# Performance work log

Hardware: AMD Instinct MI355X
Metric: run time of the kernel (lower is better)

The kernel has to match this reference:

```python
"""Hybrid streaming encoder trunk: one inference step for two request groups that share weights.

Each of DEPTH layers is
  h  = RMSNorm(x)
  P  = h @ w_in                                  one combined input projection, columns partitioned:
       [conv x_in | conv B | conv C | rwkv r | rwkv k | rwkv v | decay lora-in | icl-rate lora-in |
        gate lora-in | branch gate (conv) | branch gate (rwkv)]
  conv branch  (LFM2 short conv): u = C * x_in ; y_c = (B * causal_depthwise_conv3(u)) @ w_out_conv
  rwkv branch  (RWKV-7 time mixing): token shift on projected columns, data-dependent decay,
       in-context learning rate a, generalized delta-rule matrix state per head,
       per-head GroupNorm + bonus term, sigmoid low-rank output gate; y_r = (...) @ w_out_rwkv
  x  = x + (sigmoid(gate_c) * y_c + sigmoid(gate_r) * y_r) @ w_o
  x  = x + relu(RMSNorm(x) @ w_up)^2 @ w_down
followed by one final RMSNorm.

Inputs:
  x_prompt   (BATCH, SEQ, D_MODEL)          first chunks of new streams (no history)
  x_sample   (DEC_BATCH, DEC_SEQ, D_MODEL)  next frames of running streams
  cache_conv (DEPTH, DEC_BATCH, CONV_WIDTH-1, D_CONV)   last 2 conv input rows (u = C * x_in)
  state_shift(DEPTH, DEC_BATCH, D_MODEL)                last normalised mixer input row h (token shift)
  state_wkv  (DEPTH, DEC_BATCH, N_RWKV_HEADS, HEAD_DIM, HEAD_DIM)  RWKV-7 state S[value, key]
  followed by the per-layer weights (leading DEPTH axis) and the final norm gain.

Returns the tuple
  (y_prompt        (BATCH, SEQ, D_MODEL),
   y_sample        (DEC_BATCH, DEC_SEQ, D_MODEL),
   new_conv_prompt (DEPTH, BATCH, CONV_WIDTH-1, D_CONV),
   new_shift_prompt(DEPTH, BATCH, D_MODEL),
   new_wkv_prompt  (DEPTH, BATCH, N_RWKV_HEADS, HEAD_DIM, HEAD_DIM),
   new_conv_sample (DEPTH, DEC_BATCH, CONV_WIDTH-1, D_CONV),
   new_shift_sample(DEPTH, DEC_BATCH, D_MODEL),
   new_wkv_sample  (DEPTH, DEC_BATCH, N_RWKV_HEADS, HEAD_DIM, HEAD_DIM))
"""
import math
import jax
import jax.numpy as jnp
from jax import lax

D_MODEL = 2048
BATCH = 4
SEQ = 4096
DEPTH = 4
DEC_BATCH = 16
DEC_SEQ = 64

D_CONV = D_MODEL // 2
D_RWKV = D_MODEL // 2
HEAD_DIM = 64
N_RWKV_HEADS = D_RWKV // HEAD_DIM
CONV_WIDTH = 3
DECAY_LORA = 64
AAA_LORA = 64
GATE_LORA = 128
D_FF = 4 * D_MODEL
RMS_EPS = 1e-6
GN_EPS = 64e-5
DECAY_SCALE = math.exp(-0.5)

OFF_CIN = 0
OFF_CB = OFF_CIN + D_CONV
OFF_CC = OFF_CB + D_CONV
OFF_R = OFF_CC + D_CONV
OFF_K = OFF_R + D_RWKV
OFF_V = OFF_K + D_RWKV
OFF_WL = OFF_V + D_RWKV
OFF_AL = OFF_WL + DECAY_LORA
OFF_GL = OFF_AL + AAA_LORA
OFF_GATE_CONV = OFF_GL + GATE_LORA
OFF_GATE_RWKV = OFF_GATE_CONV + D_MODEL
D_IN = OFF_GATE_RWKV + D_MODEL
D_SHIFT = OFF_GATE_CONV - OFF_R


def rmsnorm(x, g):
    xf = x.astype(jnp.float32)
    out = xf * lax.rsqrt(jnp.mean(xf * xf, axis=-1, keepdims=True) + RMS_EPS) * g.astype(jnp.float32)
    return out.astype(x.dtype)


def wkv_scan(S0, r, w, k, kk, a, v):
    """RWKV-7 per-token recurrence. Inputs (B,T,H,N) float32, S0 (B,H,N,N) [value,key].
    S_t = S_{t-1} diag(w_t) - (S_{t-1} kk_t)(a_t*kk_t)^T + v_t k_t^T ;  y_t = S_t r_t"""
    xs = tuple(jnp.moveaxis(t, 1, 0) for t in (r, w, k, kk, a, v))

    def step(S, inp):
        r_t, w_t, k_t, kk_t, a_t, v_t = inp
        sa = jnp.einsum('bhvk,bhk->bhv', S, kk_t)
        S = (S * w_t[:, :, None, :]
             - sa[..., None] * (kk_t * a_t)[:, :, None, :]
             + v_t[..., None] * k_t[:, :, None, :])
        y = jnp.einsum('bhvk,bhk->bhv', S, r_t)
        return S, y

    S_final, ys = lax.scan(step, S0, xs)
    return jnp.moveaxis(ys, 0, 1), S_final


def layer(x, conv_state, shift_state, wkv_state,
          norm1, w_in, mu_shift, conv_w, w0, w2, a0, a2, g2, k_k, k_a, r_k,
          ln_x_w, ln_x_b, w_out_conv, w_out_rwkv, w_o, norm2, w_up, w_down):
    Bsz, T, _ = x.shape
    h = rmsnorm(x, norm1)
    P = h @ w_in

    c_in = P[..., OFF_CIN:OFF_CB]
    c_b = P[..., OFF_CB:OFF_CC]
    c_c = P[..., OFF_CC:OFF_R]
    u = c_c * c_in
    u_pad = jnp.concatenate([conv_state.astype(u.dtype), u], axis=1)
    conv = sum(conv_w[j] * u_pad[:, j:j + T] for j in range(CONV_WIDTH))
    y_conv = (c_b * conv) @ w_out_conv
    new_conv = u_pad[:, T:]

    p_cur = P[..., OFF_R:OFF_GATE_CONV]
    p_first = shift_state.astype(h.dtype)[:, None, :] @ w_in[:, OFF_R:OFF_GATE_CONV]
    p_prev = jnp.concatenate([p_first, p_cur[:, :-1]], axis=1)
    p_mix = p_cur + mu_shift * (p_prev - p_cur)
    new_shift = h[:, -1]

    r = p_mix[..., OFF_R - OFF_R:OFF_K - OFF_R]
    k = p_mix[..., OFF_K - OFF_R:OFF_V - OFF_R]
    v = p_mix[..., OFF_V - OFF_R:OFF_WL - OFF_R]
    xw = p_mix[..., OFF_WL - OFF_R:OFF_AL - OFF_R]
    xa = p_mix[..., OFF_AL - OFF_R:OFF_GL - OFF_R]
    xg = p_mix[..., OFF_GL - OFF_R:]

    d = (w0 + jnp.tanh(xw) @ w2).astype(jnp.float32)
    w = jnp.exp(-DECAY_SCALE * jax.nn.sigmoid(d))
    a = jax.nn.sigmoid((a0 + xa @ a2).astype(jnp.float32))
    g = jax.nn.sigmoid(xg) @ g2

    heads = lambda t: t.astype(jnp.float32).reshape(Bsz, T, N_RWKV_HEADS, HEAD_DIM)
    rf, kf, vf, wf, af = heads(r), heads(k), heads(v), heads(w), heads(a)
    k_k_h = k_k.astype(jnp.float32).reshape(N_RWKV_HEADS, HEAD_DIM)
    k_a_h = k_a.astype(jnp.float32).reshape(N_RWKV_HEADS, HEAD_DIM)
    kk = kf * k_k_h
    kk = kk / jnp.maximum(jnp.sqrt(jnp.sum(kk * kk, axis=-1, keepdims=True)), 1e-12)
    kf = kf * (1.0 + (af - 1.0) * k_a_h)

    y, S_new = wkv_scan(wkv_state.astype(jnp.float32), rf, wf, kf, kk, af, vf)
    mean = jnp.mean(y, axis=-1, keepdims=True)
    var = jnp.mean(jnp.square(y - mean), axis=-1, keepdims=True)
    yn = ((y - mean) * lax.rsqrt(var + GN_EPS)).reshape(Bsz, T, D_RWKV)
    yn = yn * ln_x_w.astype(jnp.float32) + ln_x_b.astype(jnp.float32)
    bonus = jnp.sum(rf * kf * r_k.astype(jnp.float32), axis=-1, keepdims=True) * vf
    y_r = (yn + bonus.reshape(Bsz, T, D_RWKV)).astype(x.dtype) * g
    y_rwkv = y_r @ w_out_rwkv

    gate_c = jax.nn.sigmoid(P[..., OFF_GATE_CONV:OFF_GATE_RWKV])
    gate_r = jax.nn.sigmoid(P[..., OFF_GATE_RWKV:])
    x = x + (gate_c * y_conv + gate_r * y_rwkv) @ w_o

    h2 = rmsnorm(x, norm2)
    x = x + jnp.square(jax.nn.relu(h2 @ w_up)) @ w_down
    return x, new_conv, new_shift, S_new.astype(wkv_state.dtype)


def trunk(x, conv_states, shift_states, wkv_states,
          norm1, w_in, mu_shift, conv_w, w0, w2, a0, a2, g2, k_k, k_a, r_k,
          ln_x_w, ln_x_b, w_out_conv, w_out_rwkv, w_o, norm2, w_up, w_down, norm_f):
    convs, shifts, wkvs = [], [], []
    for l in range(DEPTH):
        x, c, s, S = layer(x, conv_states[l], shift_states[l], wkv_states[l],
                           norm1[l], w_in[l], mu_shift[l], conv_w[l], w0[l], w2[l], a0[l], a2[l],
                           g2[l], k_k[l], k_a[l], r_k[l], ln_x_w[l], ln_x_b[l], w_out_conv[l],
                           w_out_rwkv[l], w_o[l], norm2[l], w_up[l], w_down[l])
        convs.append(c)
        shifts.append(s)
        wkvs.append(S)
    return rmsnorm(x, norm_f), jnp.stack(convs), jnp.stack(shifts), jnp.stack(wkvs)


def setup_inputs(seed: int = 0) -> dict:
    key = jax.random.key(seed)
    ks = jax.random.split(key, 32)
    nrm = lambda k, shape, s: s * jax.random.normal(k, shape, jnp.float32)
    L = DEPTH
    return {
        "x_prompt": nrm(ks[0], (BATCH, SEQ, D_MODEL), 1.0),
        "x_sample": nrm(ks[1], (DEC_BATCH, DEC_SEQ, D_MODEL), 1.0),
        "cache_conv": nrm(ks[2], (L, DEC_BATCH, CONV_WIDTH - 1, D_CONV), 1.0),
        "state_shift": nrm(ks[3], (L, DEC_BATCH, D_MODEL), 1.0),
        "state_wkv": nrm(ks[4], (L, DEC_BATCH, N_RWKV_HEADS, HEAD_DIM, HEAD_DIM), 0.5),
        "norm1": 1.0 + nrm(ks[5], (L, D_MODEL), 0.02),
        "w_in": nrm(ks[6], (L, D_MODEL, D_IN), D_MODEL ** -0.5),
        "mu_shift": jax.random.uniform(ks[7], (L, D_SHIFT), jnp.float32),
        "conv_w": nrm(ks[8], (L, CONV_WIDTH, D_CONV), CONV_WIDTH ** -0.5),
        "w0": nrm(ks[9], (L, D_RWKV), 0.5),
        "w2": nrm(ks[10], (L, DECAY_LORA, D_RWKV), DECAY_LORA ** -0.5),
        "a0": nrm(ks[11], (L, D_RWKV), 0.1),
        "a2": nrm(ks[12], (L, AAA_LORA, D_RWKV), AAA_LORA ** -0.5),
        "g2": nrm(ks[13], (L, GATE_LORA, D_RWKV), GATE_LORA ** -0.5),
        "k_k": 0.85 + nrm(ks[14], (L, D_RWKV), 0.02),
        "k_a": 1.0 + nrm(ks[15], (L, D_RWKV), 0.02),
        "r_k": nrm(ks[16], (L, N_RWKV_HEADS, HEAD_DIM), 0.1),
        "ln_x_w": 1.0 + nrm(ks[17], (L, D_RWKV), 0.02),
        "ln_x_b": nrm(ks[18], (L, D_RWKV), 0.02),
        "w_out_conv": nrm(ks[19], (L, D_CONV, D_MODEL), D_CONV ** -0.5),
        "w_out_rwkv": nrm(ks[20], (L, D_RWKV, D_MODEL), D_RWKV ** -0.5),
        "w_o": nrm(ks[21], (L, D_MODEL, D_MODEL), D_MODEL ** -0.5),
        "norm2": 1.0 + nrm(ks[22], (L, D_MODEL), 0.02),
        "w_up": nrm(ks[23], (L, D_MODEL, D_FF), D_MODEL ** -0.5),
        "w_down": nrm(ks[24], (L, D_FF, D_MODEL), D_FF ** -0.5),
        "norm_f": 1.0 + nrm(ks[25], (D_MODEL,), 0.02),
    }


def reference(x_prompt, x_sample, cache_conv, state_shift, state_wkv,
              norm1, w_in, mu_shift, conv_w, w0, w2, a0, a2, g2, k_k, k_a, r_k,
              ln_x_w, ln_x_b, w_out_conv, w_out_rwkv, w_o, norm2, w_up, w_down, norm_f):
    dt = x_prompt.dtype
    zero_conv = jnp.zeros((DEPTH, BATCH, CONV_WIDTH - 1, D_CONV), dt)
    zero_shift = jnp.zeros((DEPTH, BATCH, D_MODEL), dt)
    zero_wkv = jnp.zeros((DEPTH, BATCH, N_RWKV_HEADS, HEAD_DIM, HEAD_DIM), state_wkv.dtype)
    y_prompt, conv_p, shift_p, wkv_p = trunk(
        x_prompt, zero_conv, zero_shift, zero_wkv,
        norm1, w_in, mu_shift, conv_w, w0, w2, a0, a2, g2, k_k, k_a, r_k,
        ln_x_w, ln_x_b, w_out_conv, w_out_rwkv, w_o, norm2, w_up, w_down, norm_f)
    y_sample, conv_s, shift_s, wkv_s = trunk(
        x_sample, cache_conv, state_shift, state_wkv,
        norm1, w_in, mu_shift, conv_w, w0, w2, a0, a2, g2, k_k, k_a, r_k,
        ln_x_w, ln_x_b, w_out_conv, w_out_rwkv, w_o, norm2, w_up, w_down, norm_f)
    return (y_prompt, y_sample, conv_p, shift_p, wkv_p, conv_s, shift_s, wkv_s)
```

## Files before the change

### kernel.hip

```cpp
#include <hip/hip_runtime.h>
#include <cstdio>
#include <cstdint>

#ifndef MK_ONE_LAUNCH
#define MK_ONE_LAUNCH 1
#endif

__device__ __forceinline__ int lane_id_asm() { int v; asm volatile("v_mbcnt_lo_u32_b32 %0, -1, 0\n\tv_mbcnt_hi_u32_b32 %0, -1, %0" : "=v"(v)); return v; }

namespace pg8 {
#define PG8_LAS __attribute__((address_space(3)))
#define PG8_GAS __attribute__((address_space(1)))
typedef unsigned short bf16_t;
typedef short bf16x8 __attribute__((ext_vector_type(8)));
typedef float f32x4 __attribute__((ext_vector_type(4)));
typedef unsigned u32x4 __attribute__((ext_vector_type(4)));
typedef unsigned u32x2 __attribute__((ext_vector_type(2)));
constexpr int BM = 256, BK = 64, HALF = 128, HTB = HALF * BK * 2, STAGE_BYTES = 8 * HTB, NXCD = 8;

__host__ __device__ __forceinline__ int lds_byte(int r, int c) { const int st = (r >> 4) * 2 + (c >> 5), rr = r & 15, cc = c & 31, ob = rr * 64 + cc * 2; return st * 1024 + (ob ^ (((ob >> 9) & 1) << 5)); }
__host__ __device__ __forceinline__ void stage_rc(int b, int& R, int& C) { const int st = b / 1024, sb = b % 1024, swz = sb ^ (((sb >> 9) & 1) << 5); R = (st >> 1) * 16 + swz / 64; C = (st & 1) * 32 + (swz % 64) / 2; }
__host__ __device__ __forceinline__ int perm32(int rho) { const int n = rho >> 4, i = rho & 15; return 8 * (i >> 2) + 4 * n + (i & 3); }

struct Unit { int pm, pn, kt0, nkt, ks; };
// ... 408 lines not shown
    v += dppf<0xB1>(v); v += dppf<0x4E>(v); v += dppf<0x141>(v); v += dppf<0x140>(v);
    return (__builtin_bit_cast(float, __builtin_amdgcn_readlane(__builtin_bit_cast(int, v), 0)) + __builtin_bit_cast(float, __builtin_amdgcn_readlane(__builtin_bit_cast(int, v), 16))) +
           (__builtin_bit_cast(float, __builtin_amdgcn_readlane(__builtin_bit_cast(int, v), 32)) + __builtin_bit_cast(float, __builtin_amdgcn_readlane(__builtin_bit_cast(int, v), 48)));
}
__device__ __forceinline__ float sum8(float v) { v += dppf<0xB1>(v); v += dppf<0x4E>(v); v += dppf<0x141>(v); return v; }

__device__ __forceinline__ void p0_transpose_item(const float* W, int K, int N, bf16* WT, LAS float* scr, int item, int lane) {
    const int nblk = N / 32, kb = item / nblk, nb = item % nblk, k0 = 64 * kb, n0 = 32 * nb;
#pragma unroll 8
    for (int i = 0; i < 32; ++i) { const int kk = 2 * i + (lane >> 5); scr[kk * 33 + (lane & 31)] = ((const GAS float*)W)[(size_t)(k0 + kk) * N + n0 + (lane & 31)]; }
    LDS_WAIT(); asm volatile("" ::: "memory");
    const int c = lane & 7;
#pragma unroll
    for (int j = 0; j < 4; ++j) { const int n = (lane >> 3) + 8 * j; const LAS float* s = scr + (8 * c) * 33 + n;
        v4u o; o.x = pk2(s[0 * 33], s[1 * 33]); o.y = pk2(s[2 * 33], s[3 * 33]); o.z = pk2(s[4 * 33], s[5 * 33]); o.w = pk2(s[6 * 33], s[7 * 33]);
        *(GAS v4u*)(WT + (size_t)(n0 + n) * K + k0 + 8 * c) = o; }
    LDS_WAIT(); asm volatile("" ::: "memory");
}

__device__ __forceinline__ void phase_prologue(Frame& F) {
    const kptr_t ka = kargs(); const int lane = lane_id_asm(), tid = F.wave * 64 + lane; (void)tid; (void)ka;
    unsigned char* const ws_ = launder_s(F.ws); float* const out_ = launder_s(F.out); (void)ws_; (void)out_;
    LAS float* scr = (LAS float*)(F.lds + RING_OFF + F.wave * 16384);
    const int gw = F.vcu * NWAVES + F.wave, NGW = F.G * NWAVES;
    constexpr int I_IN = (D / 64) * (DIN / 32), I_OC = (DC / 64) * (D / 32), I_O = (D / 64) * (D / 32), I_UP = (D / 64) * (DFF / 32), I_DN = (DFF / 64) * (D / 32);
    constexpr int PER_L = I_IN + 2 * I_OC + I_O + I_UP + I_DN, NITEMS = NL * PER_L;
    for (int it = gw; it < NITEMS; it += NGW) {
        const int l = it / PER_L; int r = it % PER_L;
        if (r < I_IN) { p0_transpose_item(INP(6) + (size_t)l * D * DIN, D, DIN, (bf16*)(ws_ + WS_WIN + l * SZ_WIN), scr, r, lane); continue; } r -= I_IN;
        if (r < I_OC) { p0_transpose_item(INP(19) + (size_t)l * DC * D, DC, D, (bf16*)(ws_ + WS_WOC + l * SZ_WOC), scr, r, lane); continue; } r -= I_OC;
        if (r < I_OC) { p0_transpose_item(INP(20) + (size_t)l * DC * D, DC, D, (bf16*)(ws_ + WS_WOR + l * SZ_WOC), scr, r, lane); continue; } r -= I_OC;
        if (r < I_O) { p0_transpose_item(INP(21) + (size_t)l * D * D, D, D, (bf16*)(ws_ + WS_WO + l * SZ_WO), scr, r, lane); continue; } r -= I_O;
        if (r < I_UP) { p0_transpose_item(INP(23) + (size_t)l * D * DFF, D, DFF, (bf16*)(ws_ + WS_WUP + l * SZ_WUP), scr, r, lane); continue; } r -= I_UP;
        p0_transpose_item(INP(24) + (size_t)l * DFF * D, DFF, D, (bf16*)(ws_ + WS_WDN + l * SZ_WUP), scr, r, lane);
    }
    const int gt = (F.vcu * NWAVES + F.wave) * 64 + lane, NGT = NGW * 64;
    for (int it = gt; it < NL * 3072 * 32; it += NGT) {
        const int l = it / (3072 * 32), rr = it % (3072 * 32), n = rr >> 5, k0 = (rr & 31) * 8;
        float v[8];
#pragma unroll
        for (int j = 0; j < 8; ++j) { const int k = k0 + j; float x = 0.f;
            if (n < 1024) { if (k < 64) x = ((const GAS float*)INP(10))[((size_t)l * 64 + k) * 1024 + n]; }
            else if (n < 2048) { if (k >= 64 && k < 128) x = ((const GAS float*)INP(12))[((size_t)l * 64 + (k - 64)) * 1024 + (n - 1024)]; }
            else { if (k >= 128) x = ((const GAS float*)INP(13))[((size_t)l * 128 + (k - 128)) * 1024 + (n - 2048)]; }
            v[j] = x; }
        v4u o; o.x = pk2(v[0], v[1]); o.y = pk2(v[2], v[3]); o.z = pk2(v[4], v[5]); o.w = pk2(v[6], v[7]);
        *(GAS v4u*)((bf16*)(ws_ + WS_WLORA + l * SZ_WLORA) + (size_t)n * 256 + k0) = o;
    }
}

__device__ __forceinline__ void unpack8(const v4u w, float (&f)[8]) { f[0] = bf_lo(w.x); f[1] = bf_hi(w.x); f[2] = bf_lo(w.y); f[3] = bf_hi(w.y); f[4] = bf_lo(w.z); f[5] = bf_hi(w.z); f[6] = bf_lo(w.w); f[7] = bf_hi(w.w); }
__device__ __forceinline__ v4u pack8(const float (&f)[8]) { v4u o; o.x = pk2(f[0], f[1]); o.y = pk2(f[2], f[3]); o.z = pk2(f[4], f[5]); o.w = pk2(f[6], f[7]); return o; }
__device__ __forceinline__ void phase_norm(Frame& F, int l, int mode) {
    const kptr_t ka = kargs(); const int lane = lane_id_asm(), tid = F.wave * 64 + lane; (void)tid; (void)ka;
    unsigned char* const ws_ = launder_s(F.ws); float* const out_ = launder_s(F.out); (void)ws_; (void)out_;
    const int gw = F.vcu * NWAVES + F.wave, NGW = F.G * NWAVES;
    GAS bf16* XB = (GAS bf16*)out_; GAS bf16* XS = (GAS bf16*)(ws_ + WS_RKV); GAS bf16* HB = (GAS bf16*)(ws_ + WS_HB);
    const float* gain = (mode == 0) ? INP(5) + (size_t)l * D : (mode == 1) ? INP(22) + (size_t)l * D : INP(25);
    if (mode == 0 && gw < BS) {
        const int j = gw; GAS v2u* o8 = (GAS v2u*)(HB + (size_t)(M + j) * D) + lane;
#pragma unroll
        for (int q = 0; q < 8; ++q) { const f32x4 s = *((const GAS f32x4*)(INP(3) + ((size_t)l * BS + j) * D) + lane + 64 * q); v2u w; w.x = pk2(s.x, s.y); w.y = pk2(s.z, s.w); o8[64 * q] = w; }
    }
    f32x4 g[4][2];
#pragma unroll
    for (int q = 0; q < 4; ++q) { const GAS f32x4* gp = (const GAS f32x4*)(gain + q * 512 + lane * 8); g[q][0] = gp[0]; g[q][1] = gp[1]; }
    const bool from_in = (mode == 0 && l == 0);
    const GAS bf16* XR = (mode == 2) ? XS : XB;
    GAS bf16* XW = (mode == 1 && l == NL - 1) ? XS : XB;
    f32x4 nf[4][2]; v4u nb[4];
#define NORM_LOAD(mm) do { if (from_in) { const float* src_ = ((mm) < MP) ? INP(0) + (size_t)(mm) * D : INP(1) + (size_t)((mm) - MP) * D; \
            _Pragma("unroll") for (int q = 0; q < 4; ++q) { const GAS f32x4* p_ = (const GAS f32x4*)(src_ + q * 512 + lane * 8); nf[q][0] = p_[0]; nf[q][1] = p_[1]; } } \
        else { _Pragma("unroll") for (int q = 0; q < 4; ++q) nb[q] = *(const GAS v4u*)(XR + (size_t)(mm) * D + q * 512 + lane * 8); } } while (0)
    if (gw < M) NORM_LOAD(gw);
    for (int m = gw; m < M; m += NGW) {
        float v[4][8];
        if (from_in) {
#pragma unroll
            for (int q = 0; q < 4; ++q) { v[q][0] = nf[q][0].x; v[q][1] = nf[q][0].y; v[q][2] = nf[q][0].z; v[q][3] = nf[q][0].w; v[q][4] = nf[q][1].x; v[q][5] = nf[q][1].y; v[q][6] = nf[q][1].z; v[q][7] = nf[q][1].w; } }
// ... 28 lines not shown
#pragma unroll
        for (int q = 0; q < 4; ++q) { v[q][0] *= rstd * g[q][0].x; v[q][1] *= rstd * g[q][0].y; v[q][2] *= rstd * g[q][0].z; v[q][3] *= rstd * g[q][0].w; v[q][4] *= rstd * g[q][1].x; v[q][5] *= rstd * g[q][1].y; v[q][6] *= rstd * g[q][1].z; v[q][7] *= rstd * g[q][1].w; }
        if (mode == 2) {
#pragma unroll
            for (int q = 0; q < 4; ++q) { GAS f32x4* o = (GAS f32x4*)(out_ + (size_t)m * D + q * 512 + lane * 8); o[0] = (f32x4){v[q][0], v[q][1], v[q][2], v[q][3]}; o[1] = (f32x4){v[q][4], v[q][5], v[q][6], v[q][7]}; }
            continue; }
#pragma unroll
        for (int q = 0; q < 4; ++q) *(GAS v4u*)(HB + (size_t)m * D + q * 512 + lane * 8) = pack8(v[q]);
        if (mode == 0) {
            float* so = nullptr;
            if (m < MP) { if ((m & (TP - 1)) == TP - 1) so = out_ + O_SHIFTP + ((size_t)l * BP + (m >> 12)) * D; }
            else { const int ms = m - MP; if ((ms & (TS - 1)) == TS - 1) so = out_ + O_SHIFTS + ((size_t)l * BS + (ms >> 6)) * D; }
            if (so) {
#pragma unroll
                for (int q = 0; q < 4; ++q) { GAS f32x4* o = (GAS f32x4*)(so + q * 512 + lane * 8); o[0] = (f32x4){v[q][0], v[q][1], v[q][2], v[q][3]}; o[1] = (f32x4){v[q][4], v[q][5], v[q][6], v[q][7]}; } }
        }
    }
#undef NORM_LOAD
}

__device__ __forceinline__ void phase_mix(Frame& F, int l) {
    const kptr_t ka = kargs(); const int lane = lane_id_asm(), tid = F.wave * 64 + lane; (void)tid; (void)ka;
    unsigned char* const ws_ = launder_s(F.ws); float* const out_ = launder_s(F.out); (void)ws_; (void)out_;
    const int gw = F.vcu * NWAVES + F.wave, NGW = F.G * NWAVES;
    const GAS bf16* P = (const GAS bf16*)(ws_ + WS_PU);
    GAS bf16* ACONV = (GAS bf16*)(ws_ + WS_ACONV); GAS bf16* RKV = (GAS bf16*)(ws_ + WS_RKV); GAS bf16* LL = (GAS bf16*)(ws_ + WS_LL);
    const GAS float* mu = (const GAS float*)(INP(7) + (size_t)l * DSHIFT); const GAS float* cw = (const GAS float*)(INP(8) + (size_t)l * 3 * DC);
    constexpr int NITEM = (M / 8) * 9;
    for (int it = gw; it < NITEM; it += NGW) {
        const int tb = it / 9, ch = it - tb * 9, m0 = tb * 8;
        int b, t0, T; bool samp;
        if (m0 < MP) { b = m0 >> 12; t0 = m0 & (TP - 1); T = TP; samp = false; } else { const int ms = m0 - MP; b = ms >> 6; t0 = ms & (TS - 1); T = TS; samp = true; }
        const GAS bf16* p0 = P + (size_t)m0 * DIN;
        if (ch < 2) {
            const int c = ch * 512 + lane * 8;
            v4u rin[10], rcc[10], rcb[8];
#pragma unroll
            for (int i = 0; i < 10; ++i) if (i >= 2 || t0 > 0) { rin[i] = *(const GAS v4u*)(p0 + (ptrdiff_t)(i - 2) * DIN + c); rcc[i] = *(const GAS v4u*)(p0 + (ptrdiff_t)(i - 2) * DIN + OFF_CC + c); }
#pragma unroll
            for (int i = 0; i < 8; ++i) rcb[i] = *(const GAS v4u*)(p0 + (size_t)i * DIN + OFF_CB + c);
            float w0[8], w1[8], w2[8];
            { const f32x4 a0 = *(const GAS f32x4*)(cw + c), a1 = *(const GAS f32x4*)(cw + c + 4), b0 = *(const GAS f32x4*)(cw + DC + c), b1 = *(const GAS f32x4*)(cw + DC + c + 4), c0 = *(const GAS f32x4*)(cw + 2 * DC + c), c1 = *(const GAS f32x4*)(cw + 2 * DC + c + 4);
              w0[0] = a0.x; w0[1] = a0.y; w0[2] = a0.z; w0[3] = a0.w; w0[4] = a1.x; w0[5] = a1.y; w0[6] = a1.z; w0[7] = a1.w;
              w1[0] = b0.x; w1[1] = b0.y; w1[2] = b0.z; w1[3] = b0.w; w1[4] = b1.x; w1[5] = b1.y; w1[6] = b1.z; w1[7] = b1.w;
              w2[0] = c0.x; w2[1] = c0.y; w2[2] = c0.z; w2[3] = c0.w; w2[4] = c1.x; w2[5] = c1.y; w2[6] = c1.z; w2[7] = c1.w; }
            float um2[8], um1[8];
            if (t0 > 0) { float x[8], y[8]; unpack8(rin[0], x); unpack8(rcc[0], y);
// ... 31 lines not shown
                float prv[8]; unpack8(rc[0], prv);
#pragma unroll
                for (int i = 0; i < 8; ++i) { float cur[8], mx[8]; unpack8(rc[i + 1], cur);
#pragma unroll
                    for (int j = 0; j < 8; ++j) { mx[j] = cur[j] + muv[j] * (prv[j] - cur[j]); prv[j] = cur[j]; }
                    if (ch < 8) *(GAS v4u*)(RKV + (size_t)(m0 + i) * 3072 + cl) = pack8(mx);
                    else { const int q = cl - 3072;
                        if (q < 64) {
#pragma unroll
                            for (int j = 0; j < 8; ++j) mx[j] = tanhf(mx[j]);
                        } else if (q >= 128) {
#pragma unroll
                            for (int j = 0; j < 8; ++j) mx[j] = sigmoidf_(mx[j]);
                        }
                        *(GAS v4u*)(LL + (size_t)(m0 + i) * 256 + q) = pack8(mx); } }
            }
        }
    }
}

__device__ __forceinline__ void phase_zred(Frame& F) {
    const int lane = lane_id_asm();
    unsigned char* const ws_ = launder_s(F.ws);
    const int gw = F.vcu * NWAVES + F.wave, NGW = F.G * NWAVES;
    const GAS bf16* P = (const GAS bf16*)(ws_ + WS_PU); GAS bf16* Z = (GAS bf16*)(ws_ + WS_RKV);
    const GAS bf16* SC_ = (const GAS bf16*)(ws_ + WS_WD); const GAS bf16* SR_ = (const GAS bf16*)(ws_ + WS_AA);
    for (int it = gw; it < MS * 4; it += NGW) {
        const int r = it >> 2, q = it & 3; const size_t m = (size_t)MP + r;
        { const int c = q * 512 + lane * 8;
            float gc[8], gr[8], sc[8], sr[8], o[8];
            const v4u gcw = *(const GAS v4u*)(P + m * DIN + OFF_GC + c), grw = *(const GAS v4u*)(P + m * DIN + OFF_GR + c);
            v4u ca[4], cb[4];
#pragma unroll
            for (int k4 = 0; k4 < 4; ++k4) { const size_t off = ((size_t)k4 * MS + r) * D + c; ca[k4] = *(const GAS v4u*)(SC_ + off); cb[k4] = *(const GAS v4u*)(SR_ + off); }
            unpack8(gcw, gc); unpack8(grw, gr);
#pragma unroll
            for (int j = 0; j < 8; ++j) { sc[j] = 0.f; sr[j] = 0.f; }
#pragma unroll
            for (int k4 = 0; k4 < 4; ++k4) { float pa[8], pb[8]; unpack8(ca[k4], pa); unpack8(cb[k4], pb);
#pragma unroll
                for (int j = 0; j < 8; ++j) { sc[j] += pa[j]; sr[j] += pb[j]; } }
#pragma unroll
            for (int j = 0; j < 8; ++j) o[j] = sigmoidf_(gc[j]) * sc[j] + sigmoidf_(gr[j]) * sr[j];
            *(GAS v4u*)(Z + m * D + c) = pack8(o); }
    }
}

// ... 116 lines not shown
                const int c0 = 16 * w + 4 * fq;
                f32x4 rhs;
                if (w < 4) { const v2u qv = *(const LAS v2u*)(QK + (16 * i + fr) * CP + c0); rhs = (f32x4){bf_lo(qv.x), bf_hi(qv.x), bf_lo(qv.y), bf_hi(qv.y)}; }
                else rhs = *(const LAS f32x4*)(XF + (16 * i + fr) * XP + c0 - 64);
                rhs = rhs - acc;
#pragma unroll
                for (int r = 0; r < 4; ++r) ACCT[(c0 + r) * ATP + fr] = (bf16)f2bf(rhs[r]);
                asm volatile("" ::: "memory");
                const bf16x8 ta = *(const LAS bf16x8*)(TBt + (16 * i + fr) * TBP + 8 * fq), tb = *(const LAS bf16x8*)(ACCT + (16 * w + fr) * ATP + 8 * fq);
                const f32x4 o = mma16(ta, tb, (f32x4){0.f, 0.f, 0.f, 0.f});
                *(LAS v2u*)(PT + (16 * w + fr) * CP + 16 * i + 4 * fq) = pack4(o);
                asm volatile("" ::: "memory");
            }
        }
        lds_barrier();
        {   STAGE_LANE; bf16x8 aRK[2], aRB[2], aPT[2], aVT[2], aU0[2];
#pragma unroll
            for (int ks = 0; ks < 2; ++ks) { aRK[ks] = frag(ARK, tm, ks, lane); aRB[ks] = frag(ARB, tm, ks, lane); aPT[ks] = frag(PT, tm, ks, lane); aVT[ks] = frag(VT, tm, ks, lane); aU0[ks] = frag(U0T, tm, ks, lane); }
#pragma unroll
            for (int q = 0; q < 2; ++q) { const int tn = tn0 + q; const f32x4 z = {0.f, 0.f, 0.f, 0.f};
                f32x4 y0a = z, y0b = z, qh = z, mc = z, nca = z, ncb = z;
#pragma unroll
                for (int ks = 0; ks < 2; ++ks) { const bf16x8 bVT = frag(VT, tn, ks, lane), bU0 = frag(U0T, tn, ks, lane), bPT = frag(PT, tn, ks, lane), bBH = frag(BHT, tn, ks, lane), bKH = frag(KHT, tn, ks, lane);
                    y0a = mma16(bVT, aRK[ks], y0a); y0b = mma16(bU0, aRB[ks], y0b); qh = mma16(bPT, aRB[ks], qh); mc = mma16(bBH, aPT[ks], mc); nca = mma16(bKH, aVT[ks], nca); ncb = mma16(bBH, aU0[ks], ncb); }
                const int row = 16 * tm + fr, c0 = 16 * tn + 4 * fq; const size_t mrow = (size_t)(m0 + row);
                *(GAS v2u*)(RKV + mrow * 3072 + h * 64 + c0) = pack4(y0a - y0b);
                { const v2u rt = *(const LAS v2u*)(RT + row * CP + c0); const f32x4 rtf = {bf_lo(rt.x), bf_hi(rt.x), bf_lo(rt.y), bf_hi(rt.y)};
                  *(GAS v2u*)(RKV + mrow * 3072 + 1024 + h * 64 + c0) = pack4(rtf - qh); }
                { const float wc = WC[row]; f32x4 d;
#pragma unroll
                  for (int r = 0; r < 4; ++r) d[r] = ((c0 + r == row) ? wc : 0.f) - mc[r];
                  *(GAS v2u*)((GAS bf16*)WD + mrow * 2048 + h * 128 + c0) = pack4(d); }
                *(GAS v2u*)(AA + mrow * DC + h * 64 + c0) = pack4(nca - ncb); }
        }
        lds_barrier();
    }
}

__device__ __forceinline__ void phase_scan2(Frame& F, int l) {
    const kptr_t ka = kargs(); const int lane = lane_id_asm(), tid = F.wave * 64 + lane; (void)ka;
    unsigned char* const ws_ = launder_s(F.ws); float* const out_ = launder_s(F.out);
    constexpr int MPI = 80, SPI = 68;
    LAS float* MB = launder_l((LAS float*)(F.lds + RING_OFF));
    LAS float* NB = MB + 2 * 64 * MPI;
    LAS float* SR = NB + 2 * 1024;
    const GAS bf16* WDb = (const GAS bf16*)(ws_ + WS_WD); const GAS bf16* AAb = (const GAS bf16*)(ws_ + WS_AA); GAS bf16* SC = (GAS bf16*)(ws_ + WS_HB);
    const int G = F.G, w = F.wave, fr = lane & 15, fq = lane >> 4;
    const int mrow = tid >> 3, mc8 = (tid & 7) * 8;
    constexpr int NPI = BP * NH * 4, NSI = BS * NH * 4;
    for (int item = (int)blockIdx.x; item < NPI + NSI; item += G) {
        const bool samp = item >= NPI; const int q = samp ? item - NPI : item, seq = q >> 2, rq = q & 3, b = seq >> 4, h = seq & 15;
        const int nch = samp ? 1 : TP / 64, cidx0 = samp ? BP * NH * 64 + seq : seq * 64, m0 = samp ? MP + b * TS : b * TP;
        {   const int r = tid >> 5, jp = tid & 31; float s0 = 0.f, s1 = 0.f;
            if (samp) { const GAS float* sp = (const GAS float*)(INP(4) + ((((size_t)l * BS + b) * NH + h) * HD + rq * 16 + r) * HD + 2 * jp); s0 = sp[0]; s1 = sp[1]; }
            SR[r * SPI + 2 * jp] = s0; SR[r * SPI + 2 * jp + 1] = s1; }
        v4u am, an, bm, bn, cm, cn, dm, dn;
#define S2_LOAD(st, M_, N_) do { if ((st) < nch) { const size_t mb_ = (size_t)(m0 + (st) * 64); \
            M_ = *(const GAS v4u*)(WDb + (mb_ + mrow) * 2048 + h * 128 + mc8); \
            if (tid < 128) N_ = *(const GAS v4u*)(AAb + (mb_ + rq * 16 + mrow) * DC + h * 64 + mc8); } } while (0)
#define S2_STORE(buf, M_, N_) do { LAS float* mp_ = MB + (buf) * 64 * MPI + mrow * MPI + mc8; \
            *(LAS f32x4*)mp_ = (f32x4){bf_lo(M_.x), bf_hi(M_.x), bf_lo(M_.y), bf_hi(M_.y)}; *(LAS f32x4*)(mp_ + 4) = (f32x4){bf_lo(M_.z), bf_hi(M_.z), bf_lo(M_.w), bf_hi(M_.w)}; \
            if (tid < 128) { LAS float* np_ = NB + (buf) * 1024 + mrow * 64 + mc8; \
                *(LAS f32x4*)np_ = (f32x4){bf_lo(N_.x), bf_hi(N_.x), bf_lo(N_.y), bf_hi(N_.y)}; *(LAS f32x4*)(np_ + 4) = (f32x4){bf_lo(N_.z), bf_hi(N_.z), bf_lo(N_.w), bf_hi(N_.w)}; } } while (0)
        S2_LOAD(0, am, an); S2_LOAD(1, bm, bn); S2_LOAD(2, cm, cn); S2_LOAD(3, dm, dn);
        S2_STORE(0, am, an);
        S2_LOAD(4, am, an);
        lds_barrier();
        f32x4 sD;
#pragma unroll
        for (int r = 0; r < 4; ++r) sD[r] = (w < 4) ? SR[(4 * fq + r) * SPI + 16 * w + fr] : 0.f;
#define S2_STEP(c, M_, N_) do { \
            if ((c) + 1 < nch) S2_STORE(((c) + 1) & 1, M_, N_); \
            S2_LOAD((c) + 5, M_, N_); \
            if (w < 4) { GAS bf16* scp = SC + ((size_t)(cidx0 + (c)) * 64 + rq * 16 + 4 * fq) * 64 + 16 * w + fr; \
                _Pragma("unroll") for (int r = 0; r < 4; ++r) scp[r * 64] = (bf16)f2bf(sD[r]); \
                const LAS float* Mc = MB + ((c) & 1) * 64 * MPI; const LAS float* Nc = NB + ((c) & 1) * 1024; \
                f32x4 acc; _Pragma("unroll") for (int r = 0; r < 4; ++r) acc[r] = Nc[(4 * fq + r) * 64 + 16 * w + fr]; \
                _Pragma("unroll") for (int kk = 0; kk < 16; ++kk) acc = __builtin_amdgcn_mfma_f32_16x16x4f32(SR[fr * SPI + 4 * kk + fq], Mc[(4 * kk + fq) * MPI + 16 * w + fr], acc, 0, 0, 0); \
                sD = acc; } \
            lds_barrier(); \
            if (w < 4) { _Pragma("unroll") for (int r = 0; r < 4; ++r) SR[(4 * fq + r) * SPI + 16 * w + fr] = sD[r]; } \
            lds_barrier(); } while (0)
        for (int c = 0; c < nch; c += 4) {
            S2_STEP(c, bm, bn); if (c + 1 >= nch) break;
            S2_STEP(c + 1, cm, cn); if (c + 2 >= nch) break;
            S2_STEP(c + 2, dm, dn); if (c + 3 >= nch) break;
            S2_STEP(c + 3, am, an);
        }
#undef S2_STEP
#undef S2_LOAD
#undef S2_STORE
        if (w < 4) { GAS float* so = (GAS float*)out_ + (samp ? O_WKVS + ((((size_t)l * BS + b) * NH + h) * HD + rq * 16 + 4 * fq) * HD : O_WKVP + ((((size_t)l * BP + b) * NH + h) * HD + rq * 16 + 4 * fq) * HD) + 16 * w + fr;
#pragma unroll
            for (int r = 0; r < 4; ++r) so[r * 64] = sD[r]; }
    }
}

__device__ __forceinline__ void phase_scan3(Frame& F, int l) {
    const kptr_t ka = kargs(); const int lane = lane_id_asm(), tid = F.wave * 64 + lane; (void)ka;
    unsigned char* const ws_ = launder_s(F.ws);
    LAS bf16* QH = launder_l((LAS bf16*)(F.lds + RING_OFF)); LAS bf16* SCB = QH + 64 * CP; LAS float* YF = (LAS float*)(QH + 2 * 64 * CP); constexpr int YP = 68;
    const GAS bf16* RKV = (const GAS bf16*)(ws_ + WS_RKV); const GAS bf16* SC = (const GAS bf16*)(ws_ + WS_HB); const GAS bf16* GG = (const GAS bf16*)(ws_ + WS_GG); const GAS float* BON = (const GAS float*)(ws_ + WS_LL);
    GAS bf16* ARWKV = (GAS bf16*)(ws_ + WS_ARWKV);
    const GAS float* lnw = (const GAS float*)(INP(17) + (size_t)l * DC); const GAS float* lnb = (const GAS float*)(INP(18) + (size_t)l * DC);
    const int w = F.wave, G = F.G, tok = tid >> 3, sg = tid & 7, tm = w >> 1, tn0 = (w & 1) * 2, fr = lane & 15, fq = lane >> 4;
    v4u pqh, psc, py0, pv, pg; float pbon;
#define S3_LOAD(ci) do { int m0_, h_; chunk_coords((ci), m0_, h_); const size_t m_ = (size_t)(m0_ + tok); const int col_ = h_ * 64 + sg * 8; \
        pqh = *(const GAS v4u*)(RKV + m_ * 3072 + 1024 + col_); psc = *(const GAS v4u*)(SC + ((size_t)(ci) * 64 + tok) * 64 + sg * 8); \
        py0 = *(const GAS v4u*)(RKV + m_ * 3072 + col_); pv = *(const GAS v4u*)(RKV + m_ * 3072 + 2048 + col_); pg = *(const GAS v4u*)(GG + m_ * DC + col_); pbon = BON[m_ * NH + h_]; } while (0)
    if ((int)blockIdx.x < NCHUNK) S3_LOAD((int)blockIdx.x);
    for (int cidx = (int)blockIdx.x; cidx < NCHUNK; cidx += G) {
        int m0, h; chunk_coords(cidx, m0, h);
        const size_t m = (size_t)(m0 + tok); const int col = h * 64 + sg * 8;
        *(LAS v4u*)(QH + tok * CP + sg * 8) = pqh; *(LAS v4u*)(SCB + tok * CP + sg * 8) = psc;
// ... 16 lines not shown
            float s_ = 0.f;
#pragma unroll
            for (int j = 0; j < 8; ++j) s_ += y[j];
            const float mean = sum8(s_) * (1.f / 64.f); float qv = 0.f;
#pragma unroll
            for (int j = 0; j < 8; ++j) { y[j] -= mean; qv += y[j] * y[j]; }
            const float rstd = __builtin_amdgcn_rsqf(sum8(qv) * (1.f / 64.f) + GN_EPS);
#pragma unroll
            for (int j = 0; j < 8; ++j) ov[j] = (y[j] * rstd * lnw[col + j] + lnb[col + j] + bon * vv[j]) * g[j];
            *(GAS v4u*)(ARWKV + m * DC + col) = pack8(ov);
        }
        lds_barrier();
    }
#undef S3_LOAD
}

constexpr int NPH = 13;
constexpr int NSTEPS = 1 + NL * NPH + 1;
__global__ void __launch_bounds__(NWAVES * 64, 2) trunk_fwd(Args args) {
    extern __shared__ __attribute__((aligned(16))) unsigned char lds[];
    Frame F;
    F.lds = (LAS unsigned char*)lds;
    F.wave = __builtin_amdgcn_readfirstlane((int)threadIdx.x >> 6);
    F.G = gridDim.x; { const int bx = blockIdx.x; F.vcu = (F.G % 8 == 0) ? (bx % 8) * (F.G / 8) + bx / 8 : bx; }
    F.out = args.out; F.ws = args.ws;
    volatile LAS unsigned* MISC = (volatile LAS unsigned*)(F.lds + MISC_OFF);
    for (int u = threadIdx.x; u < (LDS_BYTES - LDSCTL_OFF) / 4; u += NWAVES * 64) ((LAS unsigned*)(F.lds + LDSCTL_OFF))[u] = 0u;
    __syncthreads();
    const int lo = args.st_lo, hi = args.st_hi;
    const bool use_bar = (hi - lo) > 1;
    unsigned* barw = (unsigned*)(F.ws + WS_CTL) + CW_BAR;
    XcdBarrier bar; bar.bar = barw; bar.x = 0; bar.st = nullptr; bar.wave = F.wave;
    if (use_bar) bar = xcd_barrier_post(barw, MISC + 8, F.wave);
#define IN(k) (lo <= (k) && (k) < hi)
#define SEAM(k) do { if (IN(k) && IN((k) + 1)) xcd_barrier(bar); } while (0)
    PG8_LAS unsigned char* ring = F.lds + RING_OFF;
    const int bx = (int)blockIdx.x;

    if (IN(0)) { phase_prologue(F); } SEAM(0);
#define WSL const int l = launder_si(lq); unsigned char* ws = launder_s(F.ws); bf16* HB = (bf16*)(ws + WS_HB); bf16* PU = (bf16*)(ws + WS_PU); bf16* Z = (bf16*)(ws + WS_RKV); (void)HB; (void)PU; (void)Z
    for (int lq = 0; lq < NL; ++lq) {
        const int s0 = 1 + lq * NPH;
        if (IN(s0 + 0)) phase_norm(F, launder_si(lq), 0);
        SEAM(s0 + 0);
        if (IN(s0 + 1)) { WSL; pg8::Gemm g{HB, (const bf16*)(ws + WS_WIN + l * SZ_WIN), MA, DIN, D}; pg8::Order S; S.init(M / 256, DIN / 256, F.G, bx, D, 13, OFF_R / 256);
            pg8::EpiBf16 E{(GAS bf16*)PU, DIN, 0}; pg8::gemm_phase<pg8::EpiBf16, pg8::Order, true, true>(ring, g, S, E, F.wave); }
        SEAM(s0 + 1);
// ... 9 lines not shown
        SEAM(s0 + 5);
        if (IN(s0 + 6)) phase_scan3(F, launder_si(lq));
        SEAM(s0 + 6);
        if (IN(s0 + 7)) { WSL; pg8::Gemm g{(const bf16*)(ws + WS_ACONV), (const bf16*)(ws + WS_WOC + l * SZ_WOC), M, D, DC}; pg8::Order S; S.init(MP / 256, D / 256, F.G, bx, DC, (MS / 256) * (D / 256) * 4, 0, 4, 4, 0);
            pg8::EpiGate E{(GAS bf16*)Z, (const GAS bf16*)(PU + OFF_GC), DIN, 0, (GAS bf16*)(ws + WS_WD), MP}; pg8::gemm_phase<pg8::EpiGate, pg8::Order, true, true>(ring, g, S, E, F.wave); }
        if (IN(s0 + 7)) { WSL; pg8::Gemm g{(const bf16*)(ws + WS_ARWKV), (const bf16*)(ws + WS_WOR + l * SZ_WOC), M, D, DC}; pg8::Order S; S.init(MP / 256, D / 256, F.G, bx, DC, (MS / 256) * (D / 256) * 4, 0, 4, 4, F.G / 2);
            pg8::EpiGate E{(GAS bf16*)Z, (const GAS bf16*)(PU + OFF_GR), DIN, 1, (GAS bf16*)(ws + WS_AA), MP}; pg8::gemm_phase<pg8::EpiGate, pg8::Order, true, true>(ring, g, S, E, F.wave); }
        SEAM(s0 + 7);
        if (IN(s0 + 8)) phase_zred(F);
        SEAM(s0 + 8);
        if (IN(s0 + 9)) { WSL; pg8::Gemm g{Z, (const bf16*)(ws + WS_WO + l * SZ_WO), M, D, D}; pg8::Order S; S.init(MP / 256, D / 256, F.G, bx, D, (MS / 256) * (D / 256) * 8, 0, 8);
            GAS bf16* XB = (GAS bf16*)launder_s(F.out); pg8::EpiRes E{XB, XB, D, (GAS bf16*)(ws + WS_WD), MP}; pg8::gemm_phase<pg8::EpiRes, pg8::Order, true, true>(ring, g, S, E, F.wave); }
        SEAM(s0 + 9);
        if (IN(s0 + 10)) phase_norm(F, launder_si(lq), 1);
        SEAM(s0 + 10);
        if (IN(s0 + 11)) { WSL; pg8::Gemm g{HB, (const bf16*)(ws + WS_WUP + l * SZ_WUP), M, DFF, D}; pg8::Order S; S.init(M / 256, DFF / 256, F.G, bx, D);
            pg8::EpiBf16 E{(GAS bf16*)PU, DFF, 1}; pg8::gemm_phase<pg8::EpiBf16, pg8::Order, true, true>(ring, g, S, E, F.wave); }
        SEAM(s0 + 11);
        if (IN(s0 + 12)) { WSL; pg8::Gemm g{PU, (const bf16*)(ws + WS_WDN + l * SZ_WUP), M, D, DFF}; pg8::Order S; S.init(MP / 256, D / 256, F.G, bx, DFF, (MS / 256) * (D / 256) * 8, 0, 8);
            GAS bf16* XB = (GAS bf16*)launder_s(F.out); GAS bf16* XO = (l == NL - 1) ? (GAS bf16*)(ws + WS_RKV) : XB;
            pg8::EpiRes E{XB, XO, D, (GAS bf16*)(ws + WS_WD), MP}; pg8::gemm_phase<pg8::EpiRes, pg8::Order, true, true>(ring, g, S, E, F.wave); }
        SEAM(s0 + 12);
    }
    if (IN(NSTEPS - 1)) phase_norm(F, 0, 2);
#undef IN
#undef SEAM
}

extern "C" void kernel_launch(void* const* d_in, const int* in_sizes, int n_in, void* d_out, int out_size, void* d_ws, size_t ws_size, hipStream_t stream) {
    static int grid = 0;
    if (grid == 0) {
        if (n_in != 26 || (size_t)out_size != O_END || ws_size < WS_END) { fprintf(stderr, "kernel_launch: shape mismatch n_in %d out %d ws %zu (need %zu)\n", n_in, out_size, ws_size, (size_t)WS_END); grid = -1; return; }
        int dev = 0, cus = 0, per_cu = 0;
        if (hipGetDevice(&dev) != hipSuccess || hipDeviceGetAttribute(&cus, hipDeviceAttributeMultiprocessorCount, dev) != hipSuccess) { grid = -1; return; }
        if (hipFuncSetAttribute((const void*)trunk_fwd, hipFuncAttributeMaxDynamicSharedMemorySize, LDS_BYTES) != hipSuccess) { fprintf(stderr, "kernel_launch: hipFuncSetAttribute failed\n"); grid = -1; return; }
        if (hipOccupancyMaxActiveBlocksPerMultiprocessor(&per_cu, (const void*)trunk_fwd, NWAVES * 64, LDS_BYTES) != hipSuccess || per_cu < 1)
            fprintf(stderr, "kernel_launch: occupancy query reports %d workgroups per CU\n", per_cu);
        (void)hipGetLastError();
        grid = cus;
    }
    if (grid < 0) return;
    if (hipMemsetAsync((char*)d_ws + WS_CTL, 0, CTL_ZERO_BYTES, stream) != hipSuccess) return;
    Args a{};
    for (int i = 0; i < 26; ++i) a.in[i] = (const float*)d_in[i];
    a.out = (float*)d_out; a.ws = (unsigned char*)d_ws;
#if MK_ONE_LAUNCH
    a.st_lo = 0; a.st_hi = NSTEPS;
// ... 9 lines not shown
```

Before: 9.777 ms.

## Run inter-chunk WKV state scan with bf16 hi/lo split MFMA

The chunked state recurrence in phase_scan2 used 16 fp32 MFMA 16x16x4 steps per update on fp32 LDS buffers. It now keeps the transition matrix in LDS as bf16 and splits the fp32 state into bf16 high and low parts, doing two bf16 MFMAs per k-step. This cuts LDS footprint and conversion work and uses the faster bf16 matrix path. The transition matrix is now written transposed by the earlier phase, and several indices are laundered to stop the compiler hoisting them. The split keeps roughly fp32 accuracy for the state, but the matrix operand itself is only bf16.

After: 9.681 ms. No clear change (-1.0%).

```diff
diff --git a/kernel.hip b/kernel.hip
--- a/kernel.hip
+++ b/kernel.hip
@@ -454,7 +454,7 @@
     const kptr_t ka = kargs(); const int lane = lane_id_asm(), tid = F.wave * 64 + lane; (void)tid; (void)ka;
     unsigned char* const ws_ = launder_s(F.ws); float* const out_ = launder_s(F.out); (void)ws_; (void)out_;
     LAS float* scr = (LAS float*)(F.lds + RING_OFF + F.wave * 16384);
-    const int gw = F.vcu * NWAVES + F.wave, NGW = F.G * NWAVES;
+    const int gw = launder_si(F.vcu * NWAVES + F.wave), NGW = F.G * NWAVES;
     constexpr int I_IN = (D / 64) * (DIN / 32), I_OC = (DC / 64) * (D / 32), I_O = (D / 64) * (D / 32), I_UP = (D / 64) * (DFF / 32), I_DN = (DFF / 64) * (D / 32);
     constexpr int PER_L = I_IN + 2 * I_OC + I_O + I_UP + I_DN, NITEMS = NL * PER_L;
     for (int it = gw; it < NITEMS; it += NGW) {
@@ -486,7 +486,7 @@
 __device__ __forceinline__ void phase_norm(Frame& F, int l, int mode) {
     const kptr_t ka = kargs(); const int lane = lane_id_asm(), tid = F.wave * 64 + lane; (void)tid; (void)ka;
     unsigned char* const ws_ = launder_s(F.ws); float* const out_ = launder_s(F.out); (void)ws_; (void)out_;
-    const int gw = F.vcu * NWAVES + F.wave, NGW = F.G * NWAVES;
+    const int gw = launder_si(F.vcu * NWAVES + F.wave), NGW = F.G * NWAVES;
     GAS bf16* XB = (GAS bf16*)out_; GAS bf16* XS = (GAS bf16*)(ws_ + WS_RKV); GAS bf16* HB = (GAS bf16*)(ws_ + WS_HB);
     const float* gain = (mode == 0) ? INP(5) + (size_t)l * D : (mode == 1) ? INP(22) + (size_t)l * D : INP(25);
     if (mode == 0 && gw < BS) {
@@ -561,7 +561,7 @@
 __device__ __forceinline__ void phase_mix(Frame& F, int l) {
     const kptr_t ka = kargs(); const int lane = lane_id_asm(), tid = F.wave * 64 + lane; (void)tid; (void)ka;
     unsigned char* const ws_ = launder_s(F.ws); float* const out_ = launder_s(F.out); (void)ws_; (void)out_;
-    const int gw = F.vcu * NWAVES + F.wave, NGW = F.G * NWAVES;
+    const int gw = launder_si(F.vcu * NWAVES + F.wave), NGW = F.G * NWAVES;
     const GAS bf16* P = (const GAS bf16*)(ws_ + WS_PU);
     GAS bf16* ACONV = (GAS bf16*)(ws_ + WS_ACONV); GAS bf16* RKV = (GAS bf16*)(ws_ + WS_RKV); GAS bf16* LL = (GAS bf16*)(ws_ + WS_LL);
     const GAS float* mu = (const GAS float*)(INP(7) + (size_t)l * DSHIFT); const GAS float* cw = (const GAS float*)(INP(8) + (size_t)l * 3 * DC);
@@ -639,7 +639,7 @@
 __device__ __forceinline__ void phase_zred(Frame& F) {
     const int lane = lane_id_asm();
     unsigned char* const ws_ = launder_s(F.ws);
-    const int gw = F.vcu * NWAVES + F.wave, NGW = F.G * NWAVES;
+    const int gw = launder_si(F.vcu * NWAVES + F.wave), NGW = F.G * NWAVES;
     const GAS bf16* P = (const GAS bf16*)(ws_ + WS_PU); GAS bf16* Z = (GAS bf16*)(ws_ + WS_RKV);
     const GAS bf16* SC_ = (const GAS bf16*)(ws_ + WS_WD); const GAS bf16* SR_ = (const GAS bf16*)(ws_ + WS_AA);
     for (int it = gw; it < MS * 4; it += NGW) {
@@ -802,15 +802,15 @@
                 f32x4 y0a = z, y0b = z, qh = z, mc = z, nca = z, ncb = z;
 #pragma unroll
                 for (int ks = 0; ks < 2; ++ks) { const bf16x8 bVT = frag(VT, tn, ks, lane), bU0 = frag(U0T, tn, ks, lane), bPT = frag(PT, tn, ks, lane), bBH = frag(BHT, tn, ks, lane), bKH = frag(KHT, tn, ks, lane);
-                    y0a = mma16(bVT, aRK[ks], y0a); y0b = mma16(bU0, aRB[ks], y0b); qh = mma16(bPT, aRB[ks], qh); mc = mma16(bBH, aPT[ks], mc); nca = mma16(bKH, aVT[ks], nca); ncb = mma16(bBH, aU0[ks], ncb); }
+                    y0a = mma16(bVT, aRK[ks], y0a); y0b = mma16(bU0, aRB[ks], y0b); qh = mma16(bPT, aRB[ks], qh); mc = mma16(aPT[ks], bBH, mc); nca = mma16(bKH, aVT[ks], nca); ncb = mma16(bBH, aU0[ks], ncb); }
                 const int row = 16 * tm + fr, c0 = 16 * tn + 4 * fq; const size_t mrow = (size_t)(m0 + row);
                 *(GAS v2u*)(RKV + mrow * 3072 + h * 64 + c0) = pack4(y0a - y0b);
                 { const v2u rt = *(const LAS v2u*)(RT + row * CP + c0); const f32x4 rtf = {bf_lo(rt.x), bf_hi(rt.x), bf_lo(rt.y), bf_hi(rt.y)};
                   *(GAS v2u*)(RKV + mrow * 3072 + 1024 + h * 64 + c0) = pack4(rtf - qh); }
-                { const float wc = WC[row]; f32x4 d;
-#pragma unroll
-                  for (int r = 0; r < 4; ++r) d[r] = ((c0 + r == row) ? wc : 0.f) - mc[r];
-                  *(GAS v2u*)((GAS bf16*)WD + mrow * 2048 + h * 128 + c0) = pack4(d); }
+                { const int jj = 16 * tn + fr, i0m = 16 * tm + 4 * fq; const float wc = WC[jj]; f32x4 d;
+#pragma unroll
+                  for (int r = 0; r < 4; ++r) d[r] = ((i0m + r == jj) ? wc : 0.f) - mc[r];
+                  *(GAS v2u*)((GAS bf16*)WD + (size_t)(m0 + jj) * 2048 + h * 128 + i0m) = pack4(d); }
                 *(GAS v2u*)(AA + mrow * DC + h * 64 + c0) = pack4(nca - ncb); }
         }
         lds_barrier();
@@ -820,10 +820,10 @@
 __device__ __forceinline__ void phase_scan2(Frame& F, int l) {
     const kptr_t ka = kargs(); const int lane = lane_id_asm(), tid = F.wave * 64 + lane; (void)ka;
     unsigned char* const ws_ = launder_s(F.ws); float* const out_ = launder_s(F.out);
-    constexpr int MPI = 80, SPI = 68;
-    LAS float* MB = launder_l((LAS float*)(F.lds + RING_OFF));
-    LAS float* NB = MB + 2 * 64 * MPI;
-    LAS float* SR = NB + 2 * 1024;
+    LAS bf16* MT = launder_l((LAS bf16*)(F.lds + RING_OFF));
+    LAS float* NB = (LAS float*)(MT + 2 * 64 * CP);
+    LAS bf16* SH = (LAS bf16*)(NB + 2 * 1024);
+    LAS bf16* SL = SH + 16 * CP;
     const GAS bf16* WDb = (const GAS bf16*)(ws_ + WS_WD); const GAS bf16* AAb = (const GAS bf16*)(ws_ + WS_AA); GAS bf16* SC = (GAS bf16*)(ws_ + WS_HB);
     const int G = F.G, w = F.wave, fr = lane & 15, fq = lane >> 4;
     const int mrow = tid >> 3, mc8 = (tid & 7) * 8;
@@ -831,35 +831,36 @@
     for (int item = (int)blockIdx.x; item < NPI + NSI; item += G) {
         const bool samp = item >= NPI; const int q = samp ? item - NPI : item, seq = q >> 2, rq = q & 3, b = seq >> 4, h = seq & 15;
         const int nch = samp ? 1 : TP / 64, cidx0 = samp ? BP * NH * 64 + seq : seq * 64, m0 = samp ? MP + b * TS : b * TP;
-        {   const int r = tid >> 5, jp = tid & 31; float s0 = 0.f, s1 = 0.f;
-            if (samp) { const GAS float* sp = (const GAS float*)(INP(4) + ((((size_t)l * BS + b) * NH + h) * HD + rq * 16 + r) * HD + 2 * jp); s0 = sp[0]; s1 = sp[1]; }
-            SR[r * SPI + 2 * jp] = s0; SR[r * SPI + 2 * jp + 1] = s1; }
+        f32x4 sD = {0.f, 0.f, 0.f, 0.f};
+        if (samp && w < 4) { const GAS float* sp = (const GAS float*)(INP(4) + ((((size_t)l * BS + b) * NH + h) * HD + rq * 16 + 4 * fq) * HD + 16 * w + fr);
+#pragma unroll
+            for (int r = 0; r < 4; ++r) sD[r] = sp[r * 64]; }
+#define S2_SPLIT() do { if (w < 4) { _Pragma("unroll") for (int r = 0; r < 4; ++r) { const unsigned hb = f2bf(sD[r]); const float lo = sD[r] - bf_lo(hb); \
+            SH[(4 * fq + r) * CP + 16 * w + fr] = (bf16)hb; SL[(4 * fq + r) * CP + 16 * w + fr] = (bf16)f2bf(lo); } } } while (0)
+        S2_SPLIT();
         v4u am, an, bm, bn, cm, cn, dm, dn;
 #define S2_LOAD(st, M_, N_) do { if ((st) < nch) { const size_t mb_ = (size_t)(m0 + (st) * 64); \
             M_ = *(const GAS v4u*)(WDb + (mb_ + mrow) * 2048 + h * 128 + mc8); \
             if (tid < 128) N_ = *(const GAS v4u*)(AAb + (mb_ + rq * 16 + mrow) * DC + h * 64 + mc8); } } while (0)
-#define S2_STORE(buf, M_, N_) do { LAS float* mp_ = MB + (buf) * 64 * MPI + mrow * MPI + mc8; \
-            *(LAS f32x4*)mp_ = (f32x4){bf_lo(M_.x), bf_hi(M_.x), bf_lo(M_.y), bf_hi(M_.y)}; *(LAS f32x4*)(mp_ + 4) = (f32x4){bf_lo(M_.z), bf_hi(M_.z), bf_lo(M_.w), bf_hi(M_.w)}; \
+#define S2_STORE(buf, M_, N_) do { *(LAS v4u*)(MT + (buf) * 64 * CP + mrow * CP + mc8) = M_; \
             if (tid < 128) { LAS float* np_ = NB + (buf) * 1024 + mrow * 64 + mc8; \
                 *(LAS f32x4*)np_ = (f32x4){bf_lo(N_.x), bf_hi(N_.x), bf_lo(N_.y), bf_hi(N_.y)}; *(LAS f32x4*)(np_ + 4) = (f32x4){bf_lo(N_.z), bf_hi(N_.z), bf_lo(N_.w), bf_hi(N_.w)}; } } while (0)
         S2_LOAD(0, am, an); S2_LOAD(1, bm, bn); S2_LOAD(2, cm, cn); S2_LOAD(3, dm, dn);
         S2_STORE(0, am, an);
         S2_LOAD(4, am, an);
         lds_barrier();
-        f32x4 sD;
-#pragma unroll
-        for (int r = 0; r < 4; ++r) sD[r] = (w < 4) ? SR[(4 * fq + r) * SPI + 16 * w + fr] : 0.f;
 #define S2_STEP(c, M_, N_) do { \
             if ((c) + 1 < nch) S2_STORE(((c) + 1) & 1, M_, N_); \
             S2_LOAD((c) + 5, M_, N_); \
             if (w < 4) { GAS bf16* scp = SC + ((size_t)(cidx0 + (c)) * 64 + rq * 16 + 4 * fq) * 64 + 16 * w + fr; \
                 _Pragma("unroll") for (int r = 0; r < 4; ++r) scp[r * 64] = (bf16)f2bf(sD[r]); \
-                const LAS float* Mc = MB + ((c) & 1) * 64 * MPI; const LAS float* Nc = NB + ((c) & 1) * 1024; \
+                const LAS bf16* Mt = MT + ((c) & 1) * 64 * CP; const LAS float* Nc = NB + ((c) & 1) * 1024; \
                 f32x4 acc; _Pragma("unroll") for (int r = 0; r < 4; ++r) acc[r] = Nc[(4 * fq + r) * 64 + 16 * w + fr]; \
-                _Pragma("unroll") for (int kk = 0; kk < 16; ++kk) acc = __builtin_amdgcn_mfma_f32_16x16x4f32(SR[fr * SPI + 4 * kk + fq], Mc[(4 * kk + fq) * MPI + 16 * w + fr], acc, 0, 0, 0); \
+                _Pragma("unroll") for (int ks = 0; ks < 2; ++ks) { const bf16x8 bm_ = frag(Mt, w, ks, lane); \
+                    acc = mma16(frag(SH, 0, ks, lane), bm_, acc); acc = mma16(frag(SL, 0, ks, lane), bm_, acc); } \
                 sD = acc; } \
             lds_barrier(); \
-            if (w < 4) { _Pragma("unroll") for (int r = 0; r < 4; ++r) SR[(4 * fq + r) * SPI + 16 * w + fr] = sD[r]; } \
+            S2_SPLIT(); \
             lds_barrier(); } while (0)
         for (int c = 0; c < nch; c += 4) {
             S2_STEP(c, bm, bn); if (c + 1 >= nch) break;
@@ -870,6 +871,7 @@
 #undef S2_STEP
 #undef S2_LOAD
 #undef S2_STORE
+#undef S2_SPLIT
         if (w < 4) { GAS float* so = (GAS float*)out_ + (samp ? O_WKVS + ((((size_t)l * BS + b) * NH + h) * HD + rq * 16 + 4 * fq) * HD : O_WKVP + ((((size_t)l * BP + b) * NH + h) * HD + rq * 16 + 4 * fq) * HD) + 16 * w + fr;
 #pragma unroll
             for (int r = 0; r < 4; ++r) so[r * 64] = sD[r]; }
@@ -932,7 +934,7 @@
     Frame F;
     F.lds = (LAS unsigned char*)lds;
     F.wave = __builtin_amdgcn_readfirstlane((int)threadIdx.x >> 6);
-    F.G = gridDim.x; { const int bx = blockIdx.x; F.vcu = (F.G % 8 == 0) ? (bx % 8) * (F.G / 8) + bx / 8 : bx; }
+    F.G = gridDim.x; { const int bx = blockIdx.x; F.vcu = launder_si((F.G % 8 == 0) ? (bx % 8) * (F.G / 8) + bx / 8 : bx); }
     F.out = args.out; F.ws = args.ws;
     volatile LAS unsigned* MISC = (volatile LAS unsigned*)(F.lds + MISC_OFF);
     for (int u = threadIdx.x; u < (LDS_BYTES - LDSCTL_OFF) / 4; u += NWAVES * 64) ((LAS unsigned*)(F.lds + LDSCTL_OFF))[u] = 0u;
@@ -988,7 +990,7 @@
             pg8::EpiRes E{XB, XO, D, (GAS bf16*)(ws + WS_WD), MP}; pg8::gemm_phase<pg8::EpiRes, pg8::Order, true, true>(ring, g, S, E, F.wave); }
         SEAM(s0 + 12);
     }
-    if (IN(NSTEPS - 1)) phase_norm(F, 0, 2);
+    { const int lo2 = launder_si(lo), hi2 = launder_si(hi); if (lo2 <= NSTEPS - 1 && NSTEPS - 1 < hi2) phase_norm(F, 0, 2); }
 #undef IN
 #undef SEAM
 }
```
